# Optimization experiments

Measured on AMD Instinct MI355X. Metric: run time of the kernel, lower is better.

## Reference

```python
import math
import jax
import jax.numpy as jnp
from jax import lax

D_MODEL = 1024
BATCH = 4
SEQ = 8192
DEPTH = 4

GRID_W = 64
CTX_LEN = 256
N_MIXERS = 2
ATTN_MIXER = 0
N_ATTN_LAYERS = (DEPTH + 1) // 2
N_SGU_LAYERS = DEPTH // 2
N_MOD = 6
EPS = 1e-6

DA_HEADS = 8
DA_HEAD_DIM = 64
DA_QK_WIDTH = DA_HEADS * 2 * DA_HEAD_DIM
DA_V_WIDTH = DA_HEADS * 2 * DA_HEAD_DIM
Q_BLOCK = 128
ROPE_THETA = 10000.0
ROPE_AXIS_DIM = DA_HEAD_DIM // 2
ROPE_PAIRS = ROPE_AXIS_DIM // 2

SGU_WIDTH = 4 * D_MODEL
SGU_HALF = SGU_WIDTH // 2
SGU_GROUPS = 8
CHUNK = 128

MLP_HIDDEN = 4 * D_MODEL


def rms_norm(x, g):
    xf = x.astype(jnp.float32)
    y = xf * lax.rsqrt(jnp.mean(xf * xf, axis=-1, keepdims=True) + EPS)
    return (y * g.astype(jnp.float32)).astype(x.dtype)


def layer_norm(x, g, b):
    xf = x.astype(jnp.float32)
    mu = jnp.mean(xf, axis=-1, keepdims=True)
    var = jnp.mean(jnp.square(xf - mu), axis=-1, keepdims=True)
    y = (xf - mu) * lax.rsqrt(var + EPS)
    return (y * g.astype(jnp.float32) + b.astype(jnp.float32)).astype(x.dtype)


def modulate(h, shift, scale):
    return h * (1 + scale) + shift


def axial_rope_tables(n_rows):
    rows = jnp.broadcast_to(jnp.arange(n_rows, dtype=jnp.float32)[:, None], (n_rows, GRID_W)).reshape(-1)
    cols = jnp.broadcast_to(jnp.arange(GRID_W, dtype=jnp.float32)[None, :], (n_rows, GRID_W)).reshape(-1)
    inv_freq = ROPE_THETA ** (-jnp.arange(ROPE_PAIRS, dtype=jnp.float32) / ROPE_PAIRS)
    ang_r = rows[:, None] * inv_freq
    ang_c = cols[:, None] * inv_freq
    ang = jnp.concatenate([ang_r, ang_r, ang_c, ang_c], axis=-1)
    return jnp.cos(ang), jnp.sin(ang)


def apply_rope(x, cos, sin):
    xs = x.reshape(x.shape[:-1] + (2, 2, ROPE_PAIRS))
    rot = jnp.stack([-xs[..., 1, :], xs[..., 0, :]], axis=-2).reshape(x.shape)
    c = cos[:, None, None, :].astype(x.dtype)
    s = sin[:, None, None, :].astype(x.dtype)
    return x * c + rot * s


def diff_attend(q, k, v, lam):
    s = jnp.einsum('bqhmd,bkhmd->mbhqk', q, k).astype(jnp.float32) * (DA_HEAD_DIM ** -0.5)
    p = jax.nn.softmax(s, axis=-1)
    a = (p[0] - lam * p[1]).astype(v.dtype)
    return jnp.einsum('bhqk,bkhe->bqhe', a, v)


def diff_heads_out(o, subln_g, lam_init, w_o):
    o = rms_norm(o, subln_g) * (1 - lam_init)
    return o.reshape(o.shape[0], o.shape[1], DA_V_WIDTH) @ w_o


def differential_attention(h_lat, h_ctx, w_qkv, w_o, lam_params, subln_g, lam_init, cos, sin, ctx_queries):
    B, S, _ = h_lat.shape
    C = h_ctx.shape[1]
    qkv = h_lat @ w_qkv
    q = apply_rope(qkv[..., :DA_QK_WIDTH].reshape(B, S, DA_HEADS, 2, DA_HEAD_DIM), cos, sin)
    k = apply_rope(qkv[..., DA_QK_WIDTH:2 * DA_QK_WIDTH].reshape(B, S, DA_HEADS, 2, DA_HEAD_DIM), cos, sin)
    v = qkv[..., 2 * DA_QK_WIDTH:].reshape(B, S, DA_HEADS, 2 * DA_HEAD_DIM)
    kv_c = h_ctx @ w_qkv[:, DA_QK_WIDTH:]
    k_c = kv_c[..., :DA_QK_WIDTH].reshape(B, C, DA_HEADS, 2, DA_HEAD_DIM)
    v_c = kv_c[..., DA_QK_WIDTH:].reshape(B, C, DA_HEADS, 2 * DA_HEAD_DIM)
    lp = lam_params.astype(jnp.float32)
    lam = jnp.exp(jnp.sum(lp[0] * lp[1])) - jnp.exp(jnp.sum(lp[2] * lp[3])) + lam_init
    k_all = jnp.concatenate([k_c, k], axis=1)
    v_all = jnp.concatenate([v_c, v], axis=1)
    n_blk = S // Q_BLOCK
    q_blocks = jnp.moveaxis(q.reshape(B, n_blk, Q_BLOCK, DA_HEADS, 2, DA_HEAD_DIM), 1, 0)
    o = lax.map(lambda qb: diff_attend(qb, k_all, v_all, lam), q_blocks)
    o = jnp.moveaxis(o, 0, 1).reshape(B, S, DA_HEADS, 2 * DA_HEAD_DIM)
    y_lat = diff_heads_out(o, subln_g, lam_init, w_o)
    y_ctx = None
    if ctx_queries:
        q_c = (h_ctx @ w_qkv[:, :DA_QK_WIDTH]).reshape(B, C, DA_HEADS, 2, DA_HEAD_DIM)
        y_ctx = diff_heads_out(diff_attend(q_c, k_c, v_c, lam), subln_g, lam_init, w_o)
    return y_lat, y_ctx


def spatial_gating_mix(h, w_in, b_in, ln_g, ln_b, w_s, b_s, w_out):
    B, N, _ = h.shape
    z = jax.nn.gelu(h @ w_in + b_in, approximate=False)
    u = z[..., :SGU_HALF]
    v = layer_norm(z[..., SGU_HALF:], ln_g, ln_b)
    v = v.reshape(B, N // CHUNK, CHUNK, SGU_GROUPS, SGU_HALF // SGU_GROUPS)
    sv = jnp.einsum('gpq,bnqgc->bnpgc', w_s, v) + b_s.T[:, :, None]
    return (u * sv.reshape(B, N, SGU_HALF)) @ w_out


def channel_mlp(h, w1, w2):
    return jnp.square(jax.nn.relu(h @ w1)) @ w2


def setup_inputs(seed: int = 0) -> dict:
    key = jax.random.key(seed)
    ks = jax.random.split(key, 24)
    f32 = jnp.float32
    D = D_MODEL

    def nrm(k, shape, scale):
        return jax.random.normal(k, shape, f32) * scale

    return {
        'x': nrm(ks[0], (BATCH, SEQ, D), 1.0),
        'c': nrm(ks[1], (BATCH, D), 1.0),
        'ctx': nrm(ks[2], (BATCH, CTX_LEN, D), 1.0),
        'c_ctx': nrm(ks[3], (D,), 1.0),
        'w_mod': nrm(ks[4], (DEPTH, D, N_MOD * D), 0.5 * D ** -0.5),
        'b_mod': nrm(ks[5], (DEPTH, N_MOD * D), 0.02),
        'norm_g': 1.0 + nrm(ks[6], (DEPTH, 4, D), 0.02),
        'da_w_qkv': nrm(ks[7], (N_ATTN_LAYERS, D, 2 * DA_QK_WIDTH + DA_V_WIDTH), D ** -0.5),
        'da_w_o': nrm(ks[8], (N_ATTN_LAYERS, DA_V_WIDTH, D), DA_V_WIDTH ** -0.5),
        'da_lambda': nrm(ks[9], (N_ATTN_LAYERS, 4, DA_HEAD_DIM), 0.1),
        'da_subln_g': 1.0 + nrm(ks[10], (N_ATTN_LAYERS, 2 * DA_HEAD_DIM), 0.02),
        'sgu_w_in': nrm(ks[11], (N_SGU_LAYERS, D, SGU_WIDTH), D ** -0.5),
        'sgu_b_in': nrm(ks[12], (N_SGU_LAYERS, SGU_WIDTH), 0.02),
        'sgu_ln_g': 1.0 + nrm(ks[13], (N_SGU_LAYERS, SGU_HALF), 0.02),
        'sgu_ln_b': nrm(ks[14], (N_SGU_LAYERS, SGU_HALF), 0.02),
        'sgu_w_s': nrm(ks[15], (N_SGU_LAYERS, SGU_GROUPS, CHUNK, CHUNK), CHUNK ** -0.5),
        'sgu_b_s': 1.0 + nrm(ks[16], (N_SGU_LAYERS, SGU_GROUPS, CHUNK), 0.02),
        'sgu_w_out': nrm(ks[17], (N_SGU_LAYERS, SGU_HALF, D), SGU_HALF ** -0.5),
        'mlp_w1': nrm(ks[18], (DEPTH, D, MLP_HIDDEN), D ** -0.5),
        'mlp_w2': nrm(ks[19], (DEPTH, MLP_HIDDEN, D), MLP_HIDDEN ** -0.5),
    }


def reference(x, c, ctx, c_ctx, w_mod, b_mod, norm_g, da_w_qkv, da_w_o, da_lambda, da_subln_g,
              sgu_w_in, sgu_b_in, sgu_ln_g, sgu_ln_b, sgu_w_s, sgu_b_s, sgu_w_out, mlp_w1, mlp_w2):
    B, S, D = x.shape
    ROWS = S // GRID_W
    cos, sin = axial_rope_tables(ROWS)
    silu_c = jax.nn.silu(c)
    silu_cc = jax.nn.silu(c_ctx)
    h_ctx = ctx
    for i in range(DEPTH):
        mixer = i % N_MIXERS
        j = i // N_MIXERS
        ctx_after = any((l % N_MIXERS) == ATTN_MIXER for l in range(i + 1, DEPTH))
        ctx_in = (mixer == ATTN_MIXER) or ctx_after
        mod = (silu_c @ w_mod[i] + b_mod[i]).reshape(B, N_MOD, 1, D)
        sh_a, sc_a, gt_a, sh_f, sc_f, gt_f = [mod[:, m] for m in range(N_MOD)]
        g_pre_a, g_post_a, g_pre_f, g_post_f = [norm_g[i, m] for m in range(4)]
        a_lat = modulate(rms_norm(x, g_pre_a), sh_a, sc_a)
        if ctx_in:
            mod_c = (silu_cc @ w_mod[i] + b_mod[i]).reshape(N_MOD, 1, D)
            csh_a, csc_a, cgt_a, csh_f, csc_f, cgt_f = [mod_c[m] for m in range(N_MOD)]
            a_ctx = modulate(rms_norm(h_ctx, g_pre_a), csh_a, csc_a)
        if mixer == ATTN_MIXER:
            lam_init = 0.8 - 0.6 * math.exp(-0.3 * i)
            y_lat, y_ctx = differential_attention(a_lat, a_ctx, da_w_qkv[j], da_w_o[j], da_lambda[j],
                                                  da_subln_g[j], lam_init, cos, sin, ctx_after)
        else:
            y_lat = spatial_gating_mix(a_lat, sgu_w_in[j], sgu_b_in[j], sgu_ln_g[j], sgu_ln_b[j],
                                       sgu_w_s[j], sgu_b_s[j], sgu_w_out[j])
            y_ctx = None
            if ctx_after:
                y_ctx = spatial_gating_mix(a_ctx, sgu_w_in[j], sgu_b_in[j], sgu_ln_g[j], sgu_ln_b[j],
                                           sgu_w_s[j], sgu_b_s[j], sgu_w_out[j])
        x = x + gt_a * rms_norm(y_lat, g_post_a)
        f_lat = channel_mlp(modulate(rms_norm(x, g_pre_f), sh_f, sc_f), mlp_w1[i], mlp_w2[i])
        x = x + gt_f * rms_norm(f_lat, g_post_f)
        if ctx_after:
            h_ctx = h_ctx + cgt_a * rms_norm(y_ctx, g_post_a)
            f_ctx = channel_mlp(modulate(rms_norm(h_ctx, g_pre_f), csh_f, csc_f), mlp_w1[i], mlp_w2[i])
            h_ctx = h_ctx + cgt_f * rms_norm(f_ctx, g_post_f)
    return x
```

## Files before the change

### kernel.hip

```cpp
#include <hip/hip_runtime.h>
#include <hip/hip_cooperative_groups.h>
#include <cstdio>
#include <cstdint>
namespace cg = cooperative_groups;

#define LAS __attribute__((address_space(3)))
typedef unsigned short bf16_t;
typedef short bf16x8 __attribute__((ext_vector_type(8)));
typedef short s16x4 __attribute__((ext_vector_type(4)));
typedef float f32x4 __attribute__((ext_vector_type(4)));
typedef float f32x2 __attribute__((ext_vector_type(2)));
typedef float f32x16 __attribute__((ext_vector_type(16)));
typedef unsigned u32x4 __attribute__((ext_vector_type(4)));
typedef unsigned u32x2 __attribute__((ext_vector_type(2)));
typedef __bf16 bf16x2_t __attribute__((ext_vector_type(2)));

constexpr int D = 1024, NB = 4, SEQ = 8192, CTX = 256, MLAT = NB * SEQ, MCTX = NB * CTX, MALL = MLAT + MCTX;
constexpr int NMOD = 6, QKVW = 3072, FF = 4096, SGUW = 4096, SGUH = 2048;
constexpr float EPS = 1e-6f;
constexpr float QSCALE = 0.125f * 1.4426950408889634f;

constexpr size_t MiB = 1u << 20;
constexpr size_t WS_MOD = 1 * MiB;
constexpr size_t WS_ROPE = 1 * MiB + 512 * 1024;
// ... 2 lines not shown
constexpr size_t WS_WQKV = 3 * MiB;
constexpr size_t WS_WO = 15 * MiB;
constexpr size_t WS_WIN = 19 * MiB;
constexpr size_t WS_WOUT = 35 * MiB;
constexpr size_t WS_W1 = 43 * MiB;
constexpr size_t WS_W2 = 75 * MiB;
constexpr size_t WS_XCTX = 107 * MiB;
constexpr size_t WS_A = 111 * MiB;
constexpr size_t WS_Y = 177 * MiB;
constexpr size_t WS_BIG = 243 * MiB;
constexpr size_t WS_END = 507 * MiB;

__device__ __forceinline__ unsigned cvt_pk_bf16(float lo, float hi) { f32x2 v = {lo, hi}; bf16x2_t b = __builtin_convertvector(v, bf16x2_t); return __builtin_bit_cast(unsigned, b); }
__device__ __forceinline__ float bf_lo(unsigned u) { return __uint_as_float(u << 16); }
__device__ __forceinline__ float bf_hi(unsigned u) { return __uint_as_float(u & 0xffff0000u); }
__device__ __forceinline__ float wave_sum(float v) {
#pragma unroll
    for (int o = 1; o < 64; o <<= 1) v += __shfl_xor(v, o);
    return v;
}

__device__ __forceinline__ int launder_s(int v) { asm volatile("" : "+s"(v)); return v; }
namespace pg8 {
constexpr int BM = 256, BK = 64, HALF = 128, HTB = HALF * BK * 2, STAGE_BYTES = 8 * HTB, NXCD = 8, WGM = 4;
__host__ __device__ __forceinline__ int lds_byte(int r, int c) { const int st = (r >> 4) * 2 + (c >> 5), rr = r & 15, cc = c & 31, ob = rr * 64 + cc * 2; return st * 1024 + (ob ^ (((ob >> 9) & 1) << 5)); }
__host__ __device__ __forceinline__ void stage_rc(int b, int& R, int& C) { const int st = b / 1024, sb = b % 1024, swz = sb ^ (((sb >> 9) & 1) << 5); R = (st >> 1) * 16 + swz / 64; C = (st & 1) * 32 + (swz % 64) / 2; }
__host__ __device__ __forceinline__ int perm32(int rho) { const int n = rho >> 4, i = rho & 15; return 8 * (i >> 2) + 4 * n + (i & 3); }

struct Unit { int pm, pn; };
struct Gemm { const bf16_t* A; const bf16_t* Bt; int M, N, K, lda; };

struct StaticOrder {
    int nM, nN, nwg, G, c, rev;
    __device__ void init(int M, int N, int G_, int c_, int rev_ = 0) { nM = M / BM; nN = N / BM; nwg = nM * nN; G = G_; c = c_; rev = rev_; }
    __device__ bool next(int i, Unit& u) const {
        const long L = (long)i * G + c; if (L >= nwg) return false;
        int wgid = (int)L; { const int q = nwg / NXCD, r = nwg % NXCD, xcd = wgid % NXCD, off = wgid / NXCD; wgid = (xcd < r ? xcd * (q + 1) : r * (q + 1) + (xcd - r) * q) + off; }
        const int nig = WGM * nN, gid = wgid / nig, fm = gid * WGM, gsz = (nM - fm) < WGM ? (nM - fm) : WGM;
        u.pm = fm + ((wgid % nig) % gsz); u.pn = (wgid % nig) / gsz; if (rev) u.pm = nM - 1 - u.pm; return true;
    }
};

__device__ __forceinline__ f32x2 gelu_pk(f32x2 v) {
    const f32x2 av = __builtin_elementwise_abs(v), d = av * 0.2316418882f + 1.0f;
    f32x2 t; t.x = __builtin_amdgcn_rcpf(d.x); t.y = __builtin_amdgcn_rcpf(d.y);
    f32x2 q = t * 0.5307027145f + (-0.7265760135f); q = q * t + 0.7107068705f; q = q * t + (-0.142248368f); q = q * t + 0.127414796f; q = q * t;
    const f32x2 s = (v * v) * (-0.72134752044f);
    f32x2 e; e.x = __builtin_amdgcn_exp2f(s.x); e.y = __builtin_amdgcn_exp2f(s.y);
    const f32x2 m = v * (q * e), r = v - m;
    f32x2 o; o.x = v.x < 0.f ? m.x : r.x; o.y = v.y < 0.f ? m.y : r.y; return o;
}

template <int ACT  > struct EpiBf16 {
    static constexpr bool PERM = true;
    bf16_t* O; int ldc; const float* bias;
    __device__ __forceinline__ void operator()(const f32x4 (&acc)[2][2][4][2], const Unit& u, int wr, int wc, int fr, int fq) const {
        const int row0 = u.pm * BM + wr * 64 + fr; const int col0 = u.pn * BM + wc * 32 + 8 * fq;
        f32x4 bv[2][2];
#pragma unroll
        for (int bj = 0; bj < 2; ++bj)
#pragma unroll
            for (int n = 0; n < 2; ++n) bv[bj][n] = bias ? *(const f32x4*)(bias + col0 + bj * HALF + 4 * n) : (f32x4){0.f, 0.f, 0.f, 0.f};
// ... 248 lines not shown
            if (p.xout_lat && lat) { float* xo = p.xout_lat + (size_t)row * D;
#pragma unroll
                for (int j = 0; j < 4; ++j) *(f32x4*)(xo + 4 * lane + 256 * j) = v[u][j]; }
            if (p.A) {
                float ss = 0.f;
#pragma unroll
                for (int j = 0; j < 4; ++j) ss += (v[u][j][0] * v[u][j][0] + v[u][j][1] * v[u][j][1]) + (v[u][j][2] * v[u][j][2] + v[u][j][3] * v[u][j][3]);
                const float r = rsqrtf(wave_sum(ss) * (1.f / D) + EPS);
                bf16_t* ar = p.A + (size_t)row * D;
#pragma unroll
                for (int j = 0; j < 4; ++j) { const f32x4 gp = *(const f32x4*)(p.g_pre + 4 * lane + 256 * j); const f32x4 sh = *(const f32x4*)(p.shift + (size_t)bb * 6144 + 4 * lane + 256 * j); const f32x4 sc = *(const f32x4*)(p.scale + (size_t)bb * 6144 + 4 * lane + 256 * j);
                    const f32x4 o = (v[u][j] * r * gp) * (sc + 1.f) + sh; u32x2 w; w.x = cvt_pk_bf16(o[0], o[1]); w.y = cvt_pk_bf16(o[2], o[3]); *(u32x2*)(ar + 4 * lane + 256 * j) = w; }
            }
        }
    }
}

constexpr int AT_STAGE = 32768;
__device__ __forceinline__ float swap32_max(float m) { auto rr = __builtin_amdgcn_permlane32_swap(__float_as_uint(m), __float_as_uint(m), false, false); return fmaxf(__uint_as_float(rr[0]), __uint_as_float(rr[1])); }
__device__ __forceinline__ float swap32_sum(float m) { auto rr = __builtin_amdgcn_permlane32_swap(__float_as_uint(m), __float_as_uint(m), false, false); return __uint_as_float(rr[0]) + __uint_as_float(rr[1]); }

__device__ __forceinline__ float at_sub(float a, float b) { return a - b; }
__device__ __forceinline__ float at_add(float a, float b) { return a + b; }
__device__ __forceinline__ void attn_unit(LAS unsigned char* lds, const bf16_t* QKV, bf16_t* O, int qrow0, int b, int h, int nt, float lam, float oscale, const float* subln_g) {
    int tid_ = threadIdx.x; asm volatile("" : "+v"(tid_)); const int tid = tid_, lane = tid & 63, wid = __builtin_amdgcn_readfirstlane(tid >> 6), r32 = lane & 31, hi = lane >> 5;
    const int map = wid >> 2, wq = wid & 3;
    const int lrow = tid >> 4, lch = tid & 15;
    const unsigned gofs = (unsigned)((lrow * QKVW + 1024 + h * 128 + lch * 8) * 2);
    const unsigned koff = (unsigned)((lch >> 3) * 8192 + lrow * 128 + (((lch & 7) ^ ((lrow >> 1) & 7)) << 4));
    const unsigned voff = (unsigned)((lch >> 2) * 4096 + (lrow >> 3) * 512 + (lrow & 7) * 64 + (lch & 3) * 16);
    u32x4 kr[2], vr[2];
#define AT_SB() __builtin_amdgcn_sched_barrier(0)
#define AT_TROW(t) (((t) < 4) ? (size_t)(MLAT + b * CTX + 64 * (t)) : (size_t)(b * SEQ + 64 * ((t) - 4)))
#define AT_GLOAD_K(t) do { const char* tb_ = (const char*)(QKV + AT_TROW(t) * QKVW) + gofs; kr[0] = *(const u32x4*)(tb_); kr[1] = *(const u32x4*)(tb_ + 32 * QKVW * 2); } while (0)
#define AT_GLOAD_V(t) do { const char* tb_ = (const char*)(QKV + AT_TROW(t) * QKVW) + gofs; vr[0] = *(const u32x4*)(tb_ + 2048); vr[1] = *(const u32x4*)(tb_ + 32 * QKVW * 2 + 2048); } while (0)
#define AT_LSTORE_K(so) do { *(LAS u32x4*)(lds + (so) + koff) = kr[0]; *(LAS u32x4*)(lds + (so) + koff + 4096) = kr[1]; } while (0)
#define AT_LSTORE_V(so) do { *(LAS u32x4*)(lds + (so) + voff) = vr[0]; *(LAS u32x4*)(lds + (so) + voff + 2048) = vr[1]; } while (0)
#define AT_MF(a, b, c) __builtin_amdgcn_mfma_f32_32x32x16_bf16((a), (b), (c), 0, 0, 0)
#define AT_KRD(s_) do { const int co_ = ((2 * (s_) + hi) ^ ksw) << 4; k0_[(s_) & 1] = *(const LAS bf16x8*)(kb_ + co_); k1_[(s_) & 1] = *(const LAS bf16x8*)(kb_ + 4096 + co_); } while (0)
#define AT_S(P0, P1, kso) do { LAS const unsigned char* kb_ = lds + (kso) + kbase; bf16x8 k0_[2], k1_[2]; const f32x16 z_ = {0.f,0.f,0.f,0.f,0.f,0.f,0.f,0.f,0.f,0.f,0.f,0.f,0.f,0.f,0.f,0.f}; \
        AT_KRD(0); AT_KRD(1); \
        P0 = AT_MF(k0_[0], qf[0], z_); P1 = AT_MF(k1_[0], qf[0], z_); AT_KRD(2); \
        P0 = AT_MF(k0_[1], qf[1], P0); P1 = AT_MF(k1_[1], qf[1], P1); AT_KRD(3); \
        P0 = AT_MF(k0_[0], qf[2], P0); P1 = AT_MF(k1_[0], qf[2], P1); \
        P0 = AT_MF(k0_[1], qf[3], P0); P1 = AT_MF(k1_[1], qf[3], P1); } while (0)
#define AT_ROWMAX(P0, P1, out) do { float ta_ = fmaxf(fmaxf(P0[0], P0[1]), P1[0]), tb_ = fmaxf(fmaxf(P0[2], P0[3]), P1[1]); ta_ = fmaxf(fmaxf(ta_, P1[2]), P1[3]); \
        _Pragma("unroll") for (int i_ = 4; i_ < 16; i_ += 4) { ta_ = fmaxf(fmaxf(ta_, P0[i_]), P0[i_ + 1]); tb_ = fmaxf(fmaxf(tb_, P0[i_ + 2]), P0[i_ + 3]); ta_ = fmaxf(fmaxf(ta_, P1[i_]), P1[i_ + 1]); tb_ = fmaxf(fmaxf(tb_, P1[i_ + 2]), P1[i_ + 3]); } \
        out = swap32_max(fmaxf(ta_, tb_)); } while (0)
#define AT_VRD(dst, c, kp) do { _Pragma("unroll") for (int k2_ = 0; k2_ < 2; ++k2_) { const int ks_ = 2 * (kp) + k2_; \
        const s16x4 lo_ = __builtin_bit_cast(s16x4, __builtin_amdgcn_ds_read_tr16_b64_v4i16((LAS s16x4*)(vb_ + (c) * 4096 + ks_ * 1024))); \
        const s16x4 hh_ = __builtin_bit_cast(s16x4, __builtin_amdgcn_ds_read_tr16_b64_v4i16((LAS s16x4*)(vb_ + (c) * 4096 + ks_ * 1024 + 512))); \
        dst[k2_] = __builtin_shufflevector(lo_, hh_, 0, 1, 2, 3, 4, 5, 6, 7); } } while (0)
#define AT_PVC(src, c, kp) do { _Pragma("unroll") for (int k2_ = 0; k2_ < 2; ++k2_) o[c] = AT_MF(src[k2_], pf[2 * (kp) + k2_], o[c]); } while (0)
#define AT_PVALL(vso, first_done) do { LAS const unsigned char* vb_ = lds + (vso) + vbase; \
        if (!(first_done)) { AT_VRD(va_, 0, 0); } \
        AT_SB(); AT_VRD(vc_, 0, 1); AT_SB(); AT_PVC(va_, 0, 0); AT_SB(); \
        AT_VRD(va_, 1, 0); AT_SB(); AT_PVC(vc_, 0, 1); AT_SB(); \
        AT_VRD(vc_, 1, 1); AT_SB(); AT_PVC(va_, 1, 0); AT_SB(); \
        AT_VRD(va_, 2, 0); AT_SB(); AT_PVC(vc_, 1, 1); AT_SB(); \
        AT_VRD(vc_, 2, 1); AT_SB(); AT_PVC(va_, 2, 0); AT_SB(); \
        AT_VRD(va_, 3, 0); AT_SB(); AT_PVC(vc_, 2, 1); AT_SB(); \
        AT_VRD(vc_, 3, 1); AT_SB(); AT_PVC(va_, 3, 0); AT_SB(); \
        AT_PVC(vc_, 3, 1); AT_SB(); } while (0)
#define AT_STEP(t, C0, C1, N0, N1, kso_next, kso_store) do { \
        const bool more1_ = (t) + 1 < nt, more2_ = (t) + 2 < nt; bf16x8 va_[2], vc_[2]; \
        if (more2_) AT_GLOAD_K((t) + 2); if (more1_) AT_GLOAD_V((t) + 1); \
        if (map == 1 && (t) > 0) AT_PVALL(vs_prev, false); \
        if (more1_) AT_S(N0, N1, kso_next); \
        float tm_; AT_ROWMAX(C0, C1, tm_); \
        if (__any(tm_ > mrun + 8.0f)) { const float mn_ = fmaxf(tm_, mrun); const float al_ = __builtin_amdgcn_exp2f(mrun - mn_); mrun = mn_; lrun *= al_; \
            _Pragma("unroll") for (int c_ = 0; c_ < 4; ++c_) _Pragma("unroll") for (int i_ = 0; i_ < 16; ++i_) o[c_][i_] *= al_; } \
        if (map == 0) { LAS const unsigned char* vb_ = lds + vs_cur + vbase; AT_VRD(va_, 0, 0); } AT_SB(); \
        float sacc_ = 0.f; \
        _Pragma("unroll") for (int i_ = 0; i_ < 16; i_ += 2) { C0[i_] = __builtin_amdgcn_exp2f(at_sub(C0[i_], mrun)); C0[i_ + 1] = __builtin_amdgcn_exp2f(at_sub(C0[i_ + 1], mrun)); C1[i_] = __builtin_amdgcn_exp2f(at_sub(C1[i_], mrun)); C1[i_ + 1] = __builtin_amdgcn_exp2f(at_sub(C1[i_ + 1], mrun)); \
            sacc_ += C0[i_]; sacc_ += C0[i_ + 1]; sacc_ += C1[i_]; sacc_ += C1[i_ + 1]; asm volatile("" : "+v"(sacc_)); } \
        lrun += sacc_; \
        { u32x4 w_; \
          w_.x = cvt_pk_bf16(C0[0], C0[1]); w_.y = cvt_pk_bf16(C0[2], C0[3]); w_.z = cvt_pk_bf16(C0[4], C0[5]); w_.w = cvt_pk_bf16(C0[6], C0[7]); pf[0] = __builtin_bit_cast(bf16x8, w_); \
          w_.x = cvt_pk_bf16(C0[8], C0[9]); w_.y = cvt_pk_bf16(C0[10], C0[11]); w_.z = cvt_pk_bf16(C0[12], C0[13]); w_.w = cvt_pk_bf16(C0[14], C0[15]); pf[1] = __builtin_bit_cast(bf16x8, w_); \
          w_.x = cvt_pk_bf16(C1[0], C1[1]); w_.y = cvt_pk_bf16(C1[2], C1[3]); w_.z = cvt_pk_bf16(C1[4], C1[5]); w_.w = cvt_pk_bf16(C1[6], C1[7]); pf[2] = __builtin_bit_cast(bf16x8, w_); \
          w_.x = cvt_pk_bf16(C1[8], C1[9]); w_.y = cvt_pk_bf16(C1[10], C1[11]); w_.z = cvt_pk_bf16(C1[12], C1[13]); w_.w = cvt_pk_bf16(C1[14], C1[15]); pf[3] = __builtin_bit_cast(bf16x8, w_); } \
        if (map == 0) AT_PVALL(vs_cur, true); \
        if (more2_) AT_LSTORE_K(kso_store); if (more1_) AT_LSTORE_V(vs_next); \
        __syncthreads(); \
        vs_prev = vs_cur; vs_cur = vs_next; vs_next = (vs_next == 32768 + 2 * 16384) ? 32768 : vs_next + 16384; } while (0)

    const int kbase = map * 8192 + r32 * 128; const int ksw = (r32 >> 1) & 7;
    const int vbase = ((lane >> 4) & 1) * 32 + (lane & 3) * 8 + (4 * hi + ((lane & 15) >> 2)) * 64;
    AT_GLOAD_K(0); AT_GLOAD_V(0);
    bf16x8 qf[4];
    { const bf16_t* qp = QKV + (size_t)(qrow0 + wq * 32 + r32) * QKVW + h * 128 + map * 64 + hi * 8;
#pragma unroll
      for (int s = 0; s < 4; ++s) qf[s] = *(const bf16x8*)(qp + 16 * s); }
    AT_LSTORE_K(0); AT_LSTORE_V(32768);
    AT_GLOAD_K(1); AT_LSTORE_K(16384);
    __syncthreads();
    f32x16 o[4], pA0, pA1, pB0, pB1;
#pragma unroll
    for (int c = 0; c < 4; ++c)
#pragma unroll
        for (int i = 0; i < 16; ++i) o[c][i] = 0.f;
#pragma unroll
    for (int i = 0; i < 16; ++i) { pB0[i] = 0.f; pB1[i] = 0.f; }
    bf16x8 pf[4];
    float mrun, lrun = 0.f;
    int vs_prev = 32768 + 2 * 16384, vs_cur = 32768, vs_next = 32768 + 16384;
    AT_S(pA0, pA1, 0);
    { float tm0; AT_ROWMAX(pA0, pA1, tm0); mrun = tm0; }
    asm volatile("s_nop 7\n\ts_nop 7" ::: "memory");
    __syncthreads();
    for (int it = 0; it < nt; it += 2) {
        AT_STEP(it,     pA0, pA1, pB0, pB1, 16384, 0);
        AT_STEP(it + 1, pB0, pB1, pA0, pA1, 0,     16384);
    }
    if (map == 1) { bf16x8 va_[2], vc_[2]; AT_PVALL(vs_prev, false); }
    __syncthreads();
#undef AT_SB
#undef AT_TROW
#undef AT_GLOAD_K
#undef AT_GLOAD_V
#undef AT_LSTORE_K
#undef AT_LSTORE_V
#undef AT_MF
#undef AT_S
#undef AT_KRD
#undef AT_ROWMAX
#undef AT_VRD
#undef AT_PVC
#undef AT_PVALL
#undef AT_STEP
    const float inv = 1.f / swap32_sum(lrun);
    LAS float* ex = (LAS float*)lds;
    if (map == 1) {
#pragma unroll
        for (int c = 0; c < 4; ++c)
#pragma unroll
            for (int i = 0; i < 16; ++i) ex[((wq * 64) + c * 16 + i) * 64 + lane] = o[c][i] * inv;
    }
    __syncthreads();
    if (map == 0) {
        float ss = 0.f;
#pragma unroll
        for (int c = 0; c < 4; ++c)
#pragma unroll
            for (int i = 0; i < 16; ++i) { const float v = o[c][i] * inv - lam * ex[((wq * 64) + c * 16 + i) * 64 + lane]; o[c][i] = v; ss += v * v; }
        ss = swap32_sum(ss);
        const float r = rsqrtf(ss * (1.f / 128.f) + EPS) * oscale;
        bf16_t* op = O + (size_t)(qrow0 + wq * 32 + r32) * D + h * 128;
#pragma unroll
        for (int c = 0; c < 4; ++c)
#pragma unroll
            for (int g4 = 0; g4 < 4; ++g4) { const int d = 32 * c + 8 * g4 + 4 * hi; const f32x4 gv = *(const f32x4*)(subln_g + d);
                u32x2 w; w.x = cvt_pk_bf16(o[c][4 * g4] * r * gv[0], o[c][4 * g4 + 1] * r * gv[1]); w.y = cvt_pk_bf16(o[c][4 * g4 + 2] * r * gv[2], o[c][4 * g4 + 3] * r * gv[3]);
                *(u32x2*)(op + d) = w; }
    }
    __syncthreads();
}

__device__ __forceinline__ void phase_attention(const Args& a, LAS unsigned char* lds, int layer, bool ctx_queries) {
    int tid_ = threadIdx.x; asm volatile("" : "+v"(tid_)); const int G = launder_s(gridDim.x), bx = launder_s(blockIdx.x), lane = tid_ & 63;
    const int j = layer >> 1;
    const float lam_init = (layer == 0) ? 0.2f : 0.47071301f;
    const float* lp = a.in[I_LAMBDA] + j * 256;
    const float s1 = wave_sum(lp[lane] * lp[64 + lane]), s2 = wave_sum(lp[128 + lane] * lp[192 + lane]);
    const float lam = expf(s1) - expf(s2) + lam_init;
    const float oscale = 1.f - lam_init;
    const bf16_t* QKV = (const bf16_t*)(a.ws + WS_BIG); bf16_t* O = (bf16_t*)(a.ws + WS_BIG + (size_t)MALL * QKVW * 2);
    const float* sg = a.in[I_SUBLN] + j * 128;
    if (G == 256) {
        const int vcu = (bx % 8) * 32 + bx / 8;
        for (int i = 0; i < 8; ++i) { const int bh = (vcu >> 5) * 4 + (i >> 1), qb = (i & 1) * 32 + (vcu & 31); const int b = bh >> 3, h = bh & 7;
            attn_unit(lds, QKV, O, b * SEQ + qb * 128, b, h, 132, lam, oscale, sg); }
    } else {
        for (int idx = bx; idx < 2048; idx += G) { const int bh = idx >> 6, qb = idx & 63; const int b = bh >> 3, h = bh & 7;
            attn_unit(lds, QKV, O, b * SEQ + qb * 128, b, h, 132, lam, oscale, sg); }
    }
    if (ctx_queries) {
        for (int idx = bx; idx < 64; idx += G) { const int bh = idx >> 1, qb = idx & 1; const int b = bh >> 3, h = bh & 7;
            attn_unit(lds, QKV, O, MLAT + b * CTX + qb * 128, b, h, 4, lam, oscale, sg); }
    }
}

__device__ __forceinline__ void phase_lnstats(const Args& a, int nrows) {
    int tid_ = threadIdx.x; asm volatile("" : "+v"(tid_)); const int tid = tid_, lane = tid & 63, wave = tid >> 6, G = launder_s(gridDim.x);
    const int gw = launder_s(blockIdx.x) * 8 + wave, NGW = G * 8;
    const bf16_t* Z = (const bf16_t*)(a.ws + WS_BIG); float* st = (float*)(a.ws + WS_LNST);
    for (int row0 = gw; row0 < nrows; row0 += 2 * NGW) {
        u32x4 w[2][4]; int rows[2]; rows[0] = row0; rows[1] = row0 + NGW; const bool ok1 = rows[1] < nrows; if (!ok1) rows[1] = row0;
#pragma unroll
        for (int u = 0; u < 2; ++u) { const bf16_t* zr = Z + (size_t)rows[u] * SGUW + SGUH;
#pragma unroll
            for (int j = 0; j < 4; ++j) w[u][j] = *(const u32x4*)(zr + 8 * lane + 512 * j); }
#pragma unroll
        for (int u = 0; u < 2; ++u) { if (u == 1 && !ok1) continue;
            float v[32]; float s = 0.f;
#pragma unroll
            for (int j = 0; j < 4; ++j) { const u32x4 x = w[u][j];
                v[8 * j + 0] = bf_lo(x.x); v[8 * j + 1] = bf_hi(x.x); v[8 * j + 2] = bf_lo(x.y); v[8 * j + 3] = bf_hi(x.y); v[8 * j + 4] = bf_lo(x.z); v[8 * j + 5] = bf_hi(x.z); v[8 * j + 6] = bf_lo(x.w); v[8 * j + 7] = bf_hi(x.w); }
#pragma unroll
            for (int i = 0; i < 32; ++i) s += v[i];
            const float mu = wave_sum(s) * (1.f / SGUH); float q = 0.f;
#pragma unroll
            for (int i = 0; i < 32; ++i) { const float d = v[i] - mu; q += d * d; }
// ... 10 lines not shown
    LAS unsigned char* vt = lds;
    LAS unsigned char* wl = lds + 67584;
    int gcur = -1;
    const int lch = tid & 31, lrow = tid >> 5;
    for (int idx = launder_s(blockIdx.x); idx < nchunks * 8; idx += G) {
        const int chunk = idx >> 3, g = idx & 7; const size_t row0 = (size_t)chunk * 128;
        if (g != gcur) {
#pragma unroll
            for (int p = 0; p < 4; ++p) { const int i = tid + 512 * p; const int row = i >> 4, ch = i & 15; const u32x4 w = *(const u32x4*)(wsb + (size_t)g * 16384 + row * 128 + ch * 8);
                *(LAS u32x4*)(wl + row * 256 + ((ch ^ (row & 15)) << 4)) = w; }
            gcur = g;
        }
        {
            f32x4 g0 = *(const f32x4*)(lng + g * 256 + lch * 8), g1 = *(const f32x4*)(lng + g * 256 + lch * 8 + 4), b0 = *(const f32x4*)(lnb + g * 256 + lch * 8), b1 = *(const f32x4*)(lnb + g * 256 + lch * 8 + 4);
#pragma unroll
            for (int p = 0; p < 8; ++p) { const int row = lrow + 16 * p; const u32x4 w = *(const u32x4*)(Z + (row0 + row) * SGUW + SGUH + g * 256 + lch * 8);
                const f32x2 ms = *(const f32x2*)(st + 2 * (row0 + row));
                f32x4 x0 = {bf_lo(w.x), bf_hi(w.x), bf_lo(w.y), bf_hi(w.y)}, x1 = {bf_lo(w.z), bf_hi(w.z), bf_lo(w.w), bf_hi(w.w)};
                x0 = (x0 - ms.x) * ms.y * g0 + b0; x1 = (x1 - ms.x) * ms.y * g1 + b1;
                u32x4 o; o.x = cvt_pk_bf16(x0[0], x0[1]); o.y = cvt_pk_bf16(x0[2], x0[3]); o.z = cvt_pk_bf16(x1[0], x1[1]); o.w = cvt_pk_bf16(x1[2], x1[3]);
                *(LAS u32x4*)(vt + (lch >> 2) * 8192 + (row >> 3) * 512 + (row & 7) * 64 + (lch & 3) * 16) = o; }
        }
        __syncthreads();
        u32x4 uu[8];
#pragma unroll
        for (int p8 = 0; p8 < 8; ++p8) { const int row = lrow + 16 * p8; uu[p8] = *(const u32x4*)(Z + (row0 + row) * SGUW + g * 256 + lch * 8); }
        f32x16 acc[4];
#pragma unroll
        for (int pb = 0; pb < 4; ++pb)
#pragma unroll
            for (int i = 0; i < 16; ++i) acc[pb][i] = 0.f;
        const int vb = wid * 8192 + ((lane >> 4) & 1) * 32 + (lane & 3) * 8 + ((lane & 15) >> 2) * 64;
#pragma unroll
        for (int ks = 0; ks < 8; ++ks) {
            const s16x4 lo = __builtin_bit_cast(s16x4, __builtin_amdgcn_ds_read_tr16_b64_v4i16((LAS s16x4*)(vt + vb + (2 * ks + hi) * 512)));
            const s16x4 hh = __builtin_bit_cast(s16x4, __builtin_amdgcn_ds_read_tr16_b64_v4i16((LAS s16x4*)(vt + vb + (2 * ks + hi) * 512 + 256)));
            const bf16x8 vf = __builtin_shufflevector(lo, hh, 0, 1, 2, 3, 4, 5, 6, 7);
#pragma unroll
            for (int pb = 0; pb < 4; ++pb) { const int row = 32 * pb + r32; const bf16x8 wf = *(const LAS bf16x8*)(wl + row * 256 + (((2 * ks + hi) ^ (row & 15)) << 4));
                acc[pb] = __builtin_amdgcn_mfma_f32_32x32x16_bf16(vf, wf, acc[pb], 0, 0, 0); }
        }
        __syncthreads();
#pragma unroll
        for (int pb = 0; pb < 4; ++pb) { const int p = 32 * pb + r32; const float bias = bs[g * 128 + p];
#pragma unroll
            for (int g4 = 0; g4 < 4; ++g4) { u32x2 w; w.x = cvt_pk_bf16(acc[pb][4 * g4] + bias, acc[pb][4 * g4 + 1] + bias); w.y = cvt_pk_bf16(acc[pb][4 * g4 + 2] + bias, acc[pb][4 * g4 + 3] + bias);
                *(LAS u32x2*)(vt + p * 520 + (32 * wid + 8 * g4 + 4 * hi) * 2) = w; } }
        __syncthreads();
        {
#pragma unroll
          for (int p8 = 0; p8 < 8; ++p8) { const int row = lrow + 16 * p8; const u32x2 s0 = *(const LAS u32x2*)(vt + row * 520 + lch * 16), s1 = *(const LAS u32x2*)(vt + row * 520 + lch * 16 + 8);
              u32x4 o; o.x = cvt_pk_bf16(bf_lo(uu[p8].x) * bf_lo(s0.x), bf_hi(uu[p8].x) * bf_hi(s0.x)); o.y = cvt_pk_bf16(bf_lo(uu[p8].y) * bf_lo(s0.y), bf_hi(uu[p8].y) * bf_hi(s0.y));
              o.z = cvt_pk_bf16(bf_lo(uu[p8].z) * bf_lo(s1.x), bf_hi(uu[p8].z) * bf_hi(s1.x)); o.w = cvt_pk_bf16(bf_lo(uu[p8].w) * bf_lo(s1.y), bf_hi(uu[p8].w) * bf_hi(s1.y));
              *(u32x4*)(Z + (row0 + row) * SGUW + g * 256 + lch * 8) = o; } }
        __syncthreads();
    }
}

__device__ __forceinline__ void ctx_gemm(LAS unsigned char* lds, const bf16_t* A, int lda, const bf16_t* Bt, int K, bf16_t* Y) {
    int tid_ = threadIdx.x; asm volatile("" : "+v"(tid_)); const int tid = tid_, lane = tid & 63, wid = __builtin_amdgcn_readfirstlane(tid >> 6), fr = lane & 15, fq = lane >> 4;
    LAS f32x4* red = (LAS f32x4*)lds;
    const int G = launder_s(gridDim.x);
    for (int idx = launder_s(blockIdx.x); idx < 256; idx += G) {
        const int tm = idx >> 4, tn = idx & 15, kw = K >> 3;
        const bf16_t* ap = A + (size_t)(MLAT + tm * 64 + fr) * lda + wid * kw + 8 * fq;
        const bf16_t* bp = Bt + (size_t)(tn * 64 + fr) * K + wid * kw + 8 * fq;
        f32x4 acc[4][4];
#pragma unroll
        for (int i = 0; i < 4; ++i)
#pragma unroll
            for (int j = 0; j < 4; ++j) acc[i][j] = (f32x4){0.f, 0.f, 0.f, 0.f};
        for (int k0 = 0; k0 < kw; k0 += 64) {
// ... 99 lines not shown
constexpr int LDS_BYTES = 147456;
constexpr int NPHASES = 32;
#ifndef MK_MASK
#define MK_MASK 0xffff
#endif
#define EN(b) ((MK_MASK >> (b)) & 1)
#ifndef MK_DUP
#define MK_DUP 0
#endif
#define DUP(b) ((MK_DUP >> (b)) & 1)

__global__ void __launch_bounds__(512) fwd_megakernel(Args a) {
    extern __shared__ __attribute__((aligned(16))) unsigned char lds_raw[];
    LAS unsigned char* lds = (LAS unsigned char*)lds_raw;
    cg::grid_group grid = cg::this_grid();
    unsigned char* ws = a.ws;
    const float* mod = (const float*)(ws + WS_MOD);
    const float* normg = a.in[I_NORMG];
    bf16_t* Xbf = (bf16_t*)(ws + WS_Y);
    bf16_t* Abuf = (bf16_t*)(ws + WS_A); bf16_t* Ybuf = Abuf; bf16_t* Big = (bf16_t*)(ws + WS_BIG);
    bf16_t* Obuf = (bf16_t*)(ws + WS_BIG + (size_t)MALL * QKVW * 2);

    volatile LAS unsigned* bst = (volatile LAS unsigned*)(lds + 131072 + 1024);
    if (threadIdx.x == 0) { bst[0] = 0u; bst[1] = 0u; }
    __syncthreads();
    XcdBarrier xbar; xbar.bar = (unsigned*)ws; xbar.x = 0; xbar.st = bst;
    for (int ph = a.ph_lo; ph < a.ph_hi; ++ph) {
        asm volatile("" : "+s"(ws));
        const int G = launder_s(gridDim.x), bxl = launder_s(blockIdx.x);
        if (ph == 0) {
            if (bxl == 0) { int t0_ = threadIdx.x; asm volatile("" : "+v"(t0_)); for (int i = t0_; i < XCD_BAR_WORDS; i += 512) __hip_atomic_store((unsigned*)a.ws + i, 0u, __ATOMIC_RELAXED, __HIP_MEMORY_SCOPE_AGENT); }
            if (EN(0)) phase_prologue(a, lds);
            if (DUP(0)) { __syncthreads(); phase_prologue(a, lds); }
        } else if (ph == 1) {
            RowPass p{}; p.xin_lat = a.in[I_X]; p.xin_ctx = a.in[I_CTX]; p.xout_lat = nullptr; p.xin_bf = nullptr; p.xout_bf = nullptr; p.Y = nullptr; p.g_post = nullptr; p.gate = nullptr;
            p.A = Abuf; p.g_pre = normg + 0 * 4096 + 0 * 1024; p.shift = mod + 0; p.scale = mod + 1024; p.nrows = MALL;
            if (EN(1)) phase_rowpass(p);
        } else {
            int layer, k;
            if (ph < 9) { layer = 0; k = ph - 2; } else if (ph < 17) { layer = 1; k = ph - 9; } else if (ph < 24) { layer = 2; k = ph - 17; } else { layer = 3; k = ph - 24; }
            const bool attn = (layer & 1) == 0; const int j = layer >> 1;
            int kind = attn ? (k == 0 ? 0 : k == 1 ? 1 : k + 1) : k;
            const bool ctx_all = layer < 2;
            const int Mfull = ctx_all ? MALL : MLAT;
            const float* lmod = mod + (size_t)layer * 5 * 6144; const float* lg = normg + layer * 4096;
            const bf16_t* cgA = nullptr; const bf16_t* cgB = nullptr; int cgLda = 0, cgK = 0;
            if (kind == 0) {
                if (attn) { pg8::Gemm g{Abuf, (const bf16_t*)(ws + WS_WQKV) + (size_t)j * QKVW * D, (layer == 2) ? MALL : Mfull, QKVW, D, D}; pg8::StaticOrder S; S.init(g.M, g.N, G, bxl);
                    pg8::EpiQKV E{Big, (const float*)(ws + WS_ROPE)}; if (EN(2)) pg8::gemm_phase<pg8::EpiQKV>(lds, g, S, E); if (DUP(2)) pg8::gemm_phase<pg8::EpiQKV>(lds, g, S, E); }
                else { pg8::Gemm g{Abuf, (const bf16_t*)(ws + WS_WIN) + (size_t)j * SGUW * D, Mfull, SGUW, D, D}; pg8::StaticOrder S; S.init(g.M, g.N, G, bxl);
// ... 1 lines not shown
            } else if (kind == 1) {
                if (attn) { if (EN(6)) phase_attention(a, lds, layer, layer == 0); if (DUP(6)) { __syncthreads(); phase_attention(a, lds, layer, layer == 0); } }
                else { if (EN(7)) phase_lnstats(a, Mfull); }
            } else if (kind == 2) {
                if (EN(8)) phase_spatial(a, lds, j, Mfull / 128);
            } else if (kind == 3) {
                if (attn) { pg8::Gemm g{Obuf, (const bf16_t*)(ws + WS_WO) + (size_t)j * D * D, MLAT, D, D, D}; pg8::StaticOrder S; S.init(g.M, g.N, G, bxl);
                    pg8::EpiBf16<0> E{Ybuf, D, nullptr}; if (EN(4)) pg8::gemm_phase<pg8::EpiBf16<0>>(lds, g, S, E); if (DUP(4)) pg8::gemm_phase<pg8::EpiBf16<0>>(lds, g, S, E); }
                else { pg8::Gemm g{Big, (const bf16_t*)(ws + WS_WOUT) + (size_t)j * D * SGUH, MLAT, D, SGUH, SGUW}; pg8::StaticOrder S; S.init(g.M, g.N, G, bxl);
                    pg8::EpiBf16<0> E{Ybuf, D, nullptr}; if (EN(4)) pg8::gemm_phase<pg8::EpiBf16<0>>(lds, g, S, E); if (DUP(4)) pg8::gemm_phase<pg8::EpiBf16<0>>(lds, g, S, E); }
                if (ctx_all) {
                    if (attn) { cgA = Obuf; cgLda = D; cgB = (const bf16_t*)(ws + WS_WO) + (size_t)j * D * D; cgK = D; }
                    else { cgA = Big; cgLda = SGUW; cgB = (const bf16_t*)(ws + WS_WOUT) + (size_t)j * D * SGUH; cgK = SGUH; } }
            } else if (kind == 4) {
                RowPass p{}; const bool first = (layer == 0);
                p.xin_lat = a.in[I_X]; p.xin_ctx = a.in[I_CTX]; p.xin_bf = first ? nullptr : Xbf; p.xout_lat = nullptr; p.xout_bf = Xbf;
                p.Y = Ybuf; p.g_post = lg + 1024; p.gate = lmod + 2 * 1024;
                p.A = Abuf; p.g_pre = lg + 2048; p.shift = lmod + 3 * 1024; p.scale = lmod + 4 * 1024; p.nrows = Mfull;
                if (EN(1)) phase_rowpass(p);
            } else if (kind == 5) {
                pg8::Gemm g{Abuf, (const bf16_t*)(ws + WS_W1) + (size_t)layer * FF * D, Mfull, FF, D, D}; pg8::StaticOrder S; S.init(g.M, g.N, G, bxl);
                pg8::EpiBf16<2> E{Big, FF, nullptr}; if (EN(5)) pg8::gemm_phase<pg8::EpiBf16<2>>(lds, g, S, E); if (DUP(5)) pg8::gemm_phase<pg8::EpiBf16<2>>(lds, g, S, E);
            } else if (kind == 6) {
                pg8::Gemm g{Big, (const bf16_t*)(ws + WS_W2) + (size_t)layer * D * FF, MLAT, D, FF, FF}; pg8::StaticOrder S; S.init(g.M, g.N, G, bxl, 1);
                pg8::EpiBf16<0> E{Ybuf, D, nullptr}; if (EN(4)) pg8::gemm_phase<pg8::EpiBf16<0>>(lds, g, S, E); if (DUP(4)) pg8::gemm_phase<pg8::EpiBf16<0>>(lds, g, S, E);
                if (ctx_all) { cgA = Big; cgLda = FF; cgB = (const bf16_t*)(ws + WS_W2) + (size_t)layer * D * FF; cgK = FF; }
            } else {
                RowPass p{}; p.xin_lat = nullptr; p.xin_ctx = nullptr; p.xin_bf = Xbf; p.xout_lat = (layer == 3) ? a.out : nullptr; p.xout_bf = (layer == 3) ? nullptr : Xbf;
                p.Y = Ybuf; p.g_post = lg + 3072; p.gate = lmod + 5 * 1024;
                if (layer < 3) { const float* nmod = mod + (size_t)(layer + 1) * 5 * 6144; p.A = Abuf; p.g_pre = normg + (layer + 1) * 4096; p.shift = nmod; p.scale = nmod + 1024; }
                else { p.A = nullptr; p.g_pre = nullptr; p.shift = nullptr; p.scale = nullptr; }
                p.nrows = (layer == 1) ? MALL : Mfull;
                if (EN(1)) phase_rowpass(p);
            }
            if (cgK) ctx_gemm(lds, cgA, cgLda, cgB, cgK, Ybuf);
        }
        if (ph + 1 < a.ph_hi) {
            if (ph == 0) { grid.sync(); xbar = xcd_barrier_post((unsigned*)a.ws, bst); }
            else { xcd_barrier(xbar); if (DUP(15)) { xcd_barrier(xbar); xcd_barrier(xbar); } }
        }
    }
}

#ifndef MK_PER_PHASE
#define MK_PER_PHASE 0
#endif
extern "C" void kernel_launch(void* const* d_in, const int* in_sizes, int n_in, void* d_out, int out_size, void* d_ws, size_t ws_size, hipStream_t stream) {
    static int grid = 0;
    if (grid == 0) {
        if (n_in != 20 || in_sizes[0] != MLAT * D || out_size != MLAT * D || ws_size < WS_END) {
            fprintf(stderr, "kernel_launch: unexpected shapes: n_in %d in0 %d out %d ws %zu (need %zu)\n", n_in, n_in > 0 ? in_sizes[0] : -1, out_size, ws_size, (size_t)WS_END); grid = -1; return; }
        int dev = 0, cus = 0, per_cu = 0;
        hipGetDevice(&dev); hipDeviceGetAttribute(&cus, hipDeviceAttributeMultiprocessorCount, dev);
        if (hipFuncSetAttribute((const void*)fwd_megakernel, hipFuncAttributeMaxDynamicSharedMemorySize, LDS_BYTES) != hipSuccess) { fprintf(stderr, "kernel_launch: hipFuncSetAttribute failed\n"); grid = -1; return; }
        if (hipOccupancyMaxActiveBlocksPerMultiprocessor(&per_cu, (const void*)fwd_megakernel, 512, LDS_BYTES) != hipSuccess || per_cu < 1) { fprintf(stderr, "kernel_launch: occupancy query says %d\n", per_cu); per_cu = 1; }
        (void)hipGetLastError();
        grid = cus * (per_cu > 1 ? 1 : per_cu);
        fprintf(stderr, "kernel_launch: grid %d (cus %d, per_cu %d)\n", grid, cus, per_cu);
    }
    if (grid < 0) return;
    Args a{};
    for (int i = 0; i < 20; ++i) a.in[i] = (const float*)d_in[i];
    a.out = (float*)d_out; a.ws = (unsigned char*)d_ws;
#if MK_PER_PHASE
    for (int ph = 0; ph < NPHASES; ++ph) { a.ph_lo = ph; a.ph_hi = ph + 1; hipLaunchKernelGGL(fwd_megakernel, dim3(grid), dim3(512), LDS_BYTES, stream, a); }
#else
    a.ph_lo = 0; a.ph_hi = NPHASES;
    void* args[] = {&a};
    hipError_t e = hipLaunchCooperativeKernel((const void*)fwd_megakernel, dim3(grid), dim3(512), args, LDS_BYTES, stream);
    if (e != hipSuccess) fprintf(stderr, "kernel_launch: cooperative launch failed: %s (grid %d)\n", hipGetErrorString(e), grid);
#endif
}
```

Baseline: 8.869 ms.

## Skip online-softmax max tracking in attention with fallback, retune GEMM grouping

```diff
diff --git a/kernel.hip b/kernel.hip
--- a/kernel.hip
+++ b/kernel.hip
@@ -48,7 +48,7 @@
 
 __device__ __forceinline__ int launder_s(int v) { asm volatile("" : "+s"(v)); return v; }
 namespace pg8 {
-constexpr int BM = 256, BK = 64, HALF = 128, HTB = HALF * BK * 2, STAGE_BYTES = 8 * HTB, NXCD = 8, WGM = 4;
+constexpr int BM = 256, BK = 64, HALF = 128, HTB = HALF * BK * 2, STAGE_BYTES = 8 * HTB, NXCD = 8, WGM = 8;
 __host__ __device__ __forceinline__ int lds_byte(int r, int c) { const int st = (r >> 4) * 2 + (c >> 5), rr = r & 15, cc = c & 31, ob = rr * 64 + cc * 2; return st * 1024 + (ob ^ (((ob >> 9) & 1) << 5)); }
 __host__ __device__ __forceinline__ void stage_rc(int b, int& R, int& C) { const int st = b / 1024, sb = b % 1024, swz = sb ^ (((sb >> 9) & 1) << 5); R = (st >> 1) * 16 + swz / 64; C = (st & 1) * 32 + (swz % 64) / 2; }
 __host__ __device__ __forceinline__ int perm32(int rho) { const int n = rho >> 4, i = rho & 15; return 8 * (i >> 2) + 4 * n + (i & 3); }
@@ -57,13 +57,13 @@
 struct Gemm { const bf16_t* A; const bf16_t* Bt; int M, N, K, lda; };
 
 struct StaticOrder {
-    int nM, nN, nwg, G, c, rev;
-    __device__ void init(int M, int N, int G_, int c_, int rev_ = 0) { nM = M / BM; nN = N / BM; nwg = nM * nN; G = G_; c = c_; rev = rev_; }
+    int nM, nN, nwg, G, c;
+    __device__ void init(int M, int N, int G_, int c_) { nM = M / BM; nN = N / BM; nwg = nM * nN; G = G_; c = c_; }
     __device__ bool next(int i, Unit& u) const {
         const long L = (long)i * G + c; if (L >= nwg) return false;
         int wgid = (int)L; { const int q = nwg / NXCD, r = nwg % NXCD, xcd = wgid % NXCD, off = wgid / NXCD; wgid = (xcd < r ? xcd * (q + 1) : r * (q + 1) + (xcd - r) * q) + off; }
         const int nig = WGM * nN, gid = wgid / nig, fm = gid * WGM, gsz = (nM - fm) < WGM ? (nM - fm) : WGM;
-        u.pm = fm + ((wgid % nig) % gsz); u.pn = (wgid % nig) / gsz; if (rev) u.pm = nM - 1 - u.pm; return true;
+        u.pm = fm + ((wgid % nig) % gsz); u.pn = (wgid % nig) / gsz; return true;
     }
 };
 
@@ -358,7 +358,7 @@
 
 __device__ __forceinline__ float at_sub(float a, float b) { return a - b; }
 __device__ __forceinline__ float at_add(float a, float b) { return a + b; }
-__device__ __forceinline__ void attn_unit(LAS unsigned char* lds, const bf16_t* QKV, bf16_t* O, int qrow0, int b, int h, int nt, float lam, float oscale, const float* subln_g) {
+template <bool FAST> __device__ __forceinline__ bool attn_unit(LAS unsigned char* lds, const bf16_t* QKV, bf16_t* O, int qrow0, int b, int h, int nt, float lam, float oscale, const float* subln_g) {
     int tid_ = threadIdx.x; asm volatile("" : "+v"(tid_)); const int tid = tid_, lane = tid & 63, wid = __builtin_amdgcn_readfirstlane(tid >> 6), r32 = lane & 31, hi = lane >> 5;
     const int map = wid >> 2, wq = wid & 3;
     const int lrow = tid >> 4, lch = tid & 15;
@@ -403,12 +403,12 @@
         if (more2_) AT_GLOAD_K((t) + 2); if (more1_) AT_GLOAD_V((t) + 1); \
         if (map == 1 && (t) > 0) AT_PVALL(vs_prev, false); \
         if (more1_) AT_S(N0, N1, kso_next); \
-        float tm_; AT_ROWMAX(C0, C1, tm_); \
+        if constexpr (!FAST) { float tm_; AT_ROWMAX(C0, C1, tm_); \
         if (__any(tm_ > mrun + 8.0f)) { const float mn_ = fmaxf(tm_, mrun); const float al_ = __builtin_amdgcn_exp2f(mrun - mn_); mrun = mn_; lrun *= al_; \
-            _Pragma("unroll") for (int c_ = 0; c_ < 4; ++c_) _Pragma("unroll") for (int i_ = 0; i_ < 16; ++i_) o[c_][i_] *= al_; } \
+            _Pragma("unroll") for (int c_ = 0; c_ < 4; ++c_) _Pragma("unroll") for (int i_ = 0; i_ < 16; ++i_) o[c_][i_] *= al_; } } \
         if (map == 0) { LAS const unsigned char* vb_ = lds + vs_cur + vbase; AT_VRD(va_, 0, 0); } AT_SB(); \
         float sacc_ = 0.f; \
-        _Pragma("unroll") for (int i_ = 0; i_ < 16; i_ += 2) { C0[i_] = __builtin_amdgcn_exp2f(at_sub(C0[i_], mrun)); C0[i_ + 1] = __builtin_amdgcn_exp2f(at_sub(C0[i_ + 1], mrun)); C1[i_] = __builtin_amdgcn_exp2f(at_sub(C1[i_], mrun)); C1[i_ + 1] = __builtin_amdgcn_exp2f(at_sub(C1[i_ + 1], mrun)); \
+        _Pragma("unroll") for (int i_ = 0; i_ < 16; i_ += 2) { C0[i_] = __builtin_amdgcn_exp2f(FAST ? C0[i_] : at_sub(C0[i_], mrun)); C0[i_ + 1] = __builtin_amdgcn_exp2f(FAST ? C0[i_ + 1] : at_sub(C0[i_ + 1], mrun)); C1[i_] = __builtin_amdgcn_exp2f(FAST ? C1[i_] : at_sub(C1[i_], mrun)); C1[i_ + 1] = __builtin_amdgcn_exp2f(FAST ? C1[i_ + 1] : at_sub(C1[i_ + 1], mrun)); \
             sacc_ += C0[i_]; sacc_ += C0[i_ + 1]; sacc_ += C1[i_]; sacc_ += C1[i_ + 1]; asm volatile("" : "+v"(sacc_)); } \
         lrun += sacc_; \
         { u32x4 w_; \
@@ -442,7 +442,7 @@
     float mrun, lrun = 0.f;
     int vs_prev = 32768 + 2 * 16384, vs_cur = 32768, vs_next = 32768 + 16384;
     AT_S(pA0, pA1, 0);
-    { float tm0; AT_ROWMAX(pA0, pA1, tm0); mrun = tm0; }
+    if constexpr (FAST) mrun = 0.f; else { float tm0; AT_ROWMAX(pA0, pA1, tm0); mrun = tm0; }
     asm volatile("s_nop 7\n\ts_nop 7" ::: "memory");
     __syncthreads();
     for (int it = 0; it < nt; it += 2) {
@@ -465,7 +465,12 @@
 #undef AT_PVC
 #undef AT_PVALL
 #undef AT_STEP
-    const float inv = 1.f / swap32_sum(lrun);
+    const float ltot = swap32_sum(lrun);
+    if constexpr (FAST) {
+        const int bad = !((ltot > 1.0e-30f) && (ltot < 1.0e30f));
+        if (__syncthreads_or(bad)) return false;
+    }
+    const float inv = 1.f / ltot;
     LAS float* ex = (LAS float*)lds;
     if (map == 1) {
 #pragma unroll
@@ -491,6 +496,7 @@
                 *(u32x2*)(op + d) = w; }
     }
     __syncthreads();
+    return true;
 }
 
 __device__ __forceinline__ void phase_attention(const Args& a, LAS unsigned char* lds, int layer, bool ctx_queries) {
@@ -503,18 +509,13 @@
     const float oscale = 1.f - lam_init;
     const bf16_t* QKV = (const bf16_t*)(a.ws + WS_BIG); bf16_t* O = (bf16_t*)(a.ws + WS_BIG + (size_t)MALL * QKVW * 2);
     const float* sg = a.in[I_SUBLN] + j * 128;
-    if (G == 256) {
-        const int vcu = (bx % 8) * 32 + bx / 8;
-        for (int i = 0; i < 8; ++i) { const int bh = (vcu >> 5) * 4 + (i >> 1), qb = (i & 1) * 32 + (vcu & 31); const int b = bh >> 3, h = bh & 7;
-            attn_unit(lds, QKV, O, b * SEQ + qb * 128, b, h, 132, lam, oscale, sg); }
-    } else {
-        for (int idx = bx; idx < 2048; idx += G) { const int bh = idx >> 6, qb = idx & 63; const int b = bh >> 3, h = bh & 7;
-            attn_unit(lds, QKV, O, b * SEQ + qb * 128, b, h, 132, lam, oscale, sg); }
-    }
-    if (ctx_queries) {
-        for (int idx = bx; idx < 64; idx += G) { const int bh = idx >> 1, qb = idx & 1; const int b = bh >> 3, h = bh & 7;
-            attn_unit(lds, QKV, O, MLAT + b * CTX + qb * 128, b, h, 4, lam, oscale, sg); }
-    }
+    unsigned fail = 0u;
+    constexpr int nlat = 8;
+#define AT_LATENT(I, B_, H_, QB_) do { const int vcu = (bx % 8) * 32 + bx / 8; const int bh_ = (vcu >> 5) * 4 + ((I) >> 1); QB_ = ((I) & 1) * 32 + (vcu & 31); B_ = bh_ >> 3; H_ = bh_ & 7; } while (0)
+    for (int i = 0; i < nlat; ++i) { int b, h, qb; AT_LATENT(i, b, h, qb); if (!attn_unit<true>(lds, QKV, O, b * SEQ + qb * 128, b, h, 132, lam, oscale, sg)) fail |= 1u << (i & 31); }
+    for (int i = 0; fail != 0u; ++i, fail >>= 1) { if (fail & 1u) { int b, h, qb; AT_LATENT(i, b, h, qb); (void)attn_unit<false>(lds, QKV, O, b * SEQ + qb * 128, b, h, 132, lam, oscale, sg); } }
+#undef AT_LATENT
+    if (ctx_queries) { for (int idx = bx; idx < 64; idx += G) { const int bh = idx >> 1, qb = idx & 1; const int b = bh >> 3, h = bh & 7; (void)attn_unit<false>(lds, QKV, O, MLAT + b * CTX + qb * 128, b, h, 4, lam, oscale, sg); } }
 }
 
 __device__ __forceinline__ void phase_lnstats(const Args& a, int nrows) {
@@ -571,9 +572,6 @@
                 *(LAS u32x4*)(vt + (lch >> 2) * 8192 + (row >> 3) * 512 + (row & 7) * 64 + (lch & 3) * 16) = o; }
         }
         __syncthreads();
-        u32x4 uu[8];
-#pragma unroll
-        for (int p8 = 0; p8 < 8; ++p8) { const int row = lrow + 16 * p8; uu[p8] = *(const u32x4*)(Z + (row0 + row) * SGUW + g * 256 + lch * 8); }
         f32x16 acc[4];
 #pragma unroll
         for (int pb = 0; pb < 4; ++pb)
@@ -596,7 +594,9 @@
             for (int g4 = 0; g4 < 4; ++g4) { u32x2 w; w.x = cvt_pk_bf16(acc[pb][4 * g4] + bias, acc[pb][4 * g4 + 1] + bias); w.y = cvt_pk_bf16(acc[pb][4 * g4 + 2] + bias, acc[pb][4 * g4 + 3] + bias);
                 *(LAS u32x2*)(vt + p * 520 + (32 * wid + 8 * g4 + 4 * hi) * 2) = w; } }
         __syncthreads();
-        {
+        { u32x4 uu[8];
+#pragma unroll
+          for (int p8 = 0; p8 < 8; ++p8) { const int row = lrow + 16 * p8; uu[p8] = *(const u32x4*)(Z + (row0 + row) * SGUW + g * 256 + lch * 8); }
 #pragma unroll
           for (int p8 = 0; p8 < 8; ++p8) { const int row = lrow + 16 * p8; const u32x2 s0 = *(const LAS u32x2*)(vt + row * 520 + lch * 16), s1 = *(const LAS u32x2*)(vt + row * 520 + lch * 16 + 8);
               u32x4 o; o.x = cvt_pk_bf16(bf_lo(uu[p8].x) * bf_lo(s0.x), bf_hi(uu[p8].x) * bf_hi(s0.x)); o.y = cvt_pk_bf16(bf_lo(uu[p8].y) * bf_lo(s0.y), bf_hi(uu[p8].y) * bf_hi(s0.y));
@@ -742,10 +742,15 @@
     bf16_t* Obuf = (bf16_t*)(ws + WS_BIG + (size_t)MALL * QKVW * 2);
 
     volatile LAS unsigned* bst = (volatile LAS unsigned*)(lds + 131072 + 1024);
-    if (threadIdx.x == 0) { bst[0] = 0u; bst[1] = 0u; }
+    { int t0_ = threadIdx.x; asm volatile("" : "+v"(t0_)); if (t0_ == 0) { bst[0] = 0u; bst[1] = 0u; } }
     __syncthreads();
     XcdBarrier xbar; xbar.bar = (unsigned*)ws; xbar.x = 0; xbar.st = bst;
-    for (int ph = a.ph_lo; ph < a.ph_hi; ++ph) {
+    if (a.ph_lo == 0) {
+        { const int bx0 = launder_s(blockIdx.x); if (bx0 == 0) { int t0_ = threadIdx.x; asm volatile("" : "+v"(t0_)); for (int i = t0_; i < XCD_BAR_WORDS; i += 512) __hip_atomic_store((unsigned*)a.ws + i, 0u, __ATOMIC_RELAXED, __HIP_MEMORY_SCOPE_AGENT); } }
+        phase_prologue(a, lds);
+        if (a.ph_hi > 1) { grid.sync(); xbar = xcd_barrier_post((unsigned*)a.ws, bst); }
+    }
+    for (int ph = (a.ph_lo > 1 ? a.ph_lo : 1); ph < a.ph_hi; ++ph) {
         asm volatile("" : "+s"(ws));
         const int G = launder_s(gridDim.x), bxl = launder_s(blockIdx.x);
         if (ph == 0) {
@@ -793,7 +798,7 @@
                 pg8::Gemm g{Abuf, (const bf16_t*)(ws + WS_W1) + (size_t)layer * FF * D, Mfull, FF, D, D}; pg8::StaticOrder S; S.init(g.M, g.N, G, bxl);
                 pg8::EpiBf16<2> E{Big, FF, nullptr}; if (EN(5)) pg8::gemm_phase<pg8::EpiBf16<2>>(lds, g, S, E); if (DUP(5)) pg8::gemm_phase<pg8::EpiBf16<2>>(lds, g, S, E);
             } else if (kind == 6) {
-                pg8::Gemm g{Big, (const bf16_t*)(ws + WS_W2) + (size_t)layer * D * FF, MLAT, D, FF, FF}; pg8::StaticOrder S; S.init(g.M, g.N, G, bxl, 1);
+                pg8::Gemm g{Big, (const bf16_t*)(ws + WS_W2) + (size_t)layer * D * FF, MLAT, D, FF, FF}; pg8::StaticOrder S; S.init(g.M, g.N, G, bxl);
                 pg8::EpiBf16<0> E{Ybuf, D, nullptr}; if (EN(4)) pg8::gemm_phase<pg8::EpiBf16<0>>(lds, g, S, E); if (DUP(4)) pg8::gemm_phase<pg8::EpiBf16<0>>(lds, g, S, E);
                 if (ctx_all) { cgA = Big; cgLda = FF; cgB = (const bf16_t*)(ws + WS_W2) + (size_t)layer * D * FF; cgK = FF; }
             } else {
@@ -807,8 +812,7 @@
             if (cgK) ctx_gemm(lds, cgA, cgLda, cgB, cgK, Ybuf);
         }
         if (ph + 1 < a.ph_hi) {
-            if (ph == 0) { grid.sync(); xbar = xcd_barrier_post((unsigned*)a.ws, bst); }
-            else { xcd_barrier(xbar); if (DUP(15)) { xcd_barrier(xbar); xcd_barrier(xbar); } }
+            xcd_barrier(xbar);
         }
     }
 }
@@ -828,6 +832,7 @@
         (void)hipGetLastError();
         grid = cus * (per_cu > 1 ? 1 : per_cu);
         fprintf(stderr, "kernel_launch: grid %d (cus %d, per_cu %d)\n", grid, cus, per_cu);
+        if (grid != 256) { fprintf(stderr, "kernel_launch: this build needs exactly 256 workgroups (one per CU); nothing launched\n"); grid = -1; return; }
     }
     if (grid < 0) return;
     Args a{};
```

Measured after the change: 8.700 ms. Within noise of the previous version (-1.9%).
